# Kernel optimization log

Measured on AMD Instinct MI355X. Metric: run time of the kernel, lower is better.

## Reference

```python
import jax
import jax.numpy as jnp
from jax import lax
import numpy as np

D_MODEL = 1024
BATCH = 8
SEQ = 4096
DEPTH = 2
DEC_BATCH = 32
DEC_SEQ = 32
PAST_LEN = 1024

CHUNK = 64
N_MIXERS = 2
N_ATTN_LAYERS = (DEPTH + 1) // 2
N_DN_LAYERS = DEPTH // 2
EPS = 1e-6
F32 = jnp.float32

WINDOW = 128
WIN_CHUNKS = WINDOW // CHUNK
ATTN_CACHE = WINDOW
N_HEADS = 16
N_KV_HEADS = 4
HEAD_DIM = 64
GQA_GROUP = N_HEADS // N_KV_HEADS
ATTN_WIDTH = N_HEADS * HEAD_DIM
KV_WIDTH = N_KV_HEADS * HEAD_DIM
ATTN_IN = 2 * ATTN_WIDTH + 2 * KV_WIDTH

DN_HEADS = 8
DN_KEY_DIM = 128
DN_VAL_DIM = 128
DN_QK_WIDTH = DN_HEADS * DN_KEY_DIM
DN_V_WIDTH = DN_HEADS * DN_VAL_DIM
DN_CONV_DIM = 2 * DN_QK_WIDTH + DN_V_WIDTH
CONV_WIDTH = 4
DN_IN = DN_CONV_DIM + DN_V_WIDTH + 2 * DN_HEADS


def rmsnorm(x, g):
    xf = x.astype(F32)
    y = xf * lax.rsqrt(jnp.mean(xf * xf, axis=-1, keepdims=True) + EPS) * g.astype(F32)
    return y.astype(x.dtype)


def l2norm(x):
    return x * lax.rsqrt(jnp.sum(x * x, axis=-1, keepdims=True) + EPS)


def alibi_slopes():
    return 2.0 ** (-8.0 * jnp.arange(1, N_HEADS + 1, dtype=F32) / N_HEADS)


def sink_attention(q, k, v, q_pos, k_pos, k_valid, sinks):
    s = jnp.einsum('bnqkgd,bnskd->bnkgqs', q.astype(F32), k.astype(F32)) * (HEAD_DIM ** -0.5)
    slopes = alibi_slopes().reshape(N_KV_HEADS, GQA_GROUP, 1, 1)
    dist = jnp.abs(q_pos[:, :, None] - k_pos[:, None, :])
    s = s - slopes * dist[:, None, None]
    s = jnp.where(k_valid[:, None, None, None, :], s, -jnp.inf)
    sink = sinks.astype(F32).reshape(N_KV_HEADS, GQA_GROUP, 1, 1)
    m = jnp.maximum(jnp.max(s, axis=-1, keepdims=True), sink)
    p = jnp.exp(s - m)
    den = jnp.sum(p, axis=-1, keepdims=True) + jnp.exp(sink - m)
    return jnp.einsum('bnkgqs,bnskd->bnqkgd', p / den, v.astype(F32))


def attn_project(h, w_in):
    B, L, _ = h.shape
    q, k, v, gate = jnp.split(h @ w_in, [ATTN_WIDTH, ATTN_WIDTH + KV_WIDTH, ATTN_WIDTH + 2 * KV_WIDTH], axis=-1)
    return (q.reshape(B, L, N_KV_HEADS, GQA_GROUP, HEAD_DIM),
            k.reshape(B, L, N_KV_HEADS, HEAD_DIM),
            v.reshape(B, L, N_KV_HEADS, HEAD_DIM), gate)


def attn_prompt(h, w_in, sinks, w_out):
    B, L, _ = h.shape
    nc = L // CHUNK
    q, k, v, gate = attn_project(h, w_in)

    def band(t):
        tc = t.reshape(B, nc, CHUNK, N_KV_HEADS, HEAD_DIM)
        tp = jnp.pad(tc, ((0, 0), (WIN_CHUNKS, 0), (0, 0), (0, 0), (0, 0)))
        return jnp.concatenate([tp[:, j:j + nc] for j in range(WIN_CHUNKS + 1)], axis=2)

    qb = q.reshape(B, nc, CHUNK, N_KV_HEADS, GQA_GROUP, HEAD_DIM)
    q_pos = (jnp.arange(nc)[:, None] * CHUNK + jnp.arange(CHUNK)[None, :]).astype(F32)
    k_pos = (jnp.arange(nc)[:, None] - WIN_CHUNKS) * CHUNK + jnp.arange((WIN_CHUNKS + 1) * CHUNK)[None, :]
    o = sink_attention(qb, band(k), band(v), q_pos, k_pos.astype(F32), k_pos >= 0, sinks)
    o = o.reshape(B, L, ATTN_WIDTH).astype(h.dtype)
    y = (o * jax.nn.silu(gate)) @ w_out
    return y, k[:, L - ATTN_CACHE:], v[:, L - ATTN_CACHE:]


def attn_sample(h, cache_k, cache_v, w_in, sinks, w_out):
    B, T, _ = h.shape
    C = cache_k.shape[1]
    q, k, v, gate = attn_project(h, w_in)
    k_all = jnp.concatenate([cache_k.astype(k.dtype), k], axis=1)
    v_all = jnp.concatenate([cache_v.astype(v.dtype), v], axis=1)
    q_pos = (PAST_LEN + jnp.arange(T))[None, :].astype(F32)
    k_pos = (PAST_LEN - C + jnp.arange(C + T))[None, :].astype(F32)
    valid = jnp.ones((1, C + T), dtype=bool)
    o = sink_attention(q[:, None], k_all[:, None], v_all[:, None], q_pos, k_pos, valid, sinks)
    o = o.reshape(B, T, ATTN_WIDTH).astype(h.dtype)
    y = (o * jax.nn.silu(gate)) @ w_out
    return y, k_all[:, T:], v_all[:, T:]


def causal_conv(x, hist, w):
    L = x.shape[1]
    xp = jnp.concatenate([hist.astype(x.dtype), x], axis=1)
    y = sum(xp[:, j:j + L] * w[j] for j in range(CONV_WIDTH))
    return jax.nn.silu(y), xp[:, L:]


def gated_delta_chunked(q, k, v, g, beta, s0, chunk):
    B, L, H, dk = q.shape
    dv = v.shape[-1]
    n = L // chunk
    blk4 = lambda t: t.reshape(B, n, chunk, H, t.shape[-1]).transpose(0, 1, 3, 2, 4)
    q, k, v = blk4(q), blk4(k), blk4(v)
    g = g.reshape(B, n, chunk, H).transpose(0, 1, 3, 2)
    beta = beta.reshape(B, n, chunk, H).transpose(0, 1, 3, 2)
    gc = jnp.cumsum(g, axis=-1)
    tri = jnp.tril(jnp.ones((chunk, chunk), dtype=bool))
    strict = jnp.tril(jnp.ones((chunk, chunk), dtype=bool), -1)
    decay = jnp.exp(jnp.where(tri, gc[..., :, None] - gc[..., None, :], -jnp.inf))
    kb = k * beta[..., None]
    vb = v * beta[..., None]
    m = jnp.where(strict, jnp.einsum('bnhid,bnhjd->bnhij', kb, k) * decay, 0.0)
    a = m + jnp.eye(chunk, dtype=F32)
    rhs = jnp.concatenate([vb, kb * jnp.exp(gc)[..., None]], axis=-1)
    sol = lax.linalg.triangular_solve(a, rhs, left_side=True, lower=True, unit_diagonal=True)
    u, w = sol[..., :dv], sol[..., dv:]
    intra = jnp.where(tri, jnp.einsum('bnhid,bnhjd->bnhij', q, k) * decay, 0.0)

    def step(s, xs):
        qi, ki, ui, wi, gi, ai = xs
        v_new = ui - jnp.einsum('bhcd,bhde->bhce', wi, s)
        o = jnp.einsum('bhcd,bhde->bhce', qi * jnp.exp(gi)[..., None], s) + jnp.einsum('bhij,bhje->bhie', ai, v_new)
        g_last = gi[..., -1]
        s = s * jnp.exp(g_last)[..., None, None] + jnp.einsum(
            'bhcd,bhce->bhde', ki * jnp.exp(g_last[..., None] - gi)[..., None], v_new)
        return s, o

    xs = tuple(jnp.moveaxis(t, 1, 0) for t in (q, k, u, w, gc, intra))
    s_fin, o = lax.scan(step, s0, xs)
    o = o.transpose(1, 0, 3, 2, 4).reshape(B, L, H, dv)
    return o, s_fin


def deltanet_branch(h, conv_hist, s0, w_in, conv_w, a_log, dt_bias, norm_g, w_out):
    B, L, _ = h.shape
    qkv, z, b, a = jnp.split(h @ w_in, [DN_CONV_DIM, DN_CONV_DIM + DN_V_WIDTH, DN_CONV_DIM + DN_V_WIDTH + DN_HEADS], axis=-1)
    qkv, new_hist = causal_conv(qkv, conv_hist, conv_w)
    q, k, v = jnp.split(qkv.astype(F32), [DN_QK_WIDTH, 2 * DN_QK_WIDTH], axis=-1)
    q = l2norm(q.reshape(B, L, DN_HEADS, DN_KEY_DIM)) * (DN_KEY_DIM ** -0.5)
    k = l2norm(k.reshape(B, L, DN_HEADS, DN_KEY_DIM))
    v = v.reshape(B, L, DN_HEADS, DN_VAL_DIM)
    beta = jax.nn.sigmoid(b.astype(F32))
    g = -jnp.exp(a_log.astype(F32)) * jax.nn.softplus(a.astype(F32) + dt_bias.astype(F32))
    o, s_new = gated_delta_chunked(q, k, v, g, beta, s0.astype(F32), min(CHUNK, L))
    o = rmsnorm(o, norm_g) * jax.nn.silu(z.astype(F32).reshape(B, L, DN_HEADS, DN_VAL_DIM))
    o = o.reshape(B, L, DN_V_WIDTH).astype(h.dtype)
    return o @ w_out, new_hist, s_new.astype(s0.dtype)


def setup_inputs(seed: int = 0) -> dict:
    key = jax.random.key(seed)
    ks = jax.random.split(key, 20)
    nrm = lambda k, shape, scale: scale * jax.random.normal(k, shape, F32)
    dt = jnp.exp(jax.random.uniform(ks[15], (N_DN_LAYERS, DN_HEADS), F32, np.log(1e-3), np.log(1e-1)))
    return {
        'x_prompt': nrm(ks[0], (BATCH, SEQ, D_MODEL), 1.0),
        'x_sample': nrm(ks[1], (DEC_BATCH, DEC_SEQ, D_MODEL), 1.0),
        'cache_k': nrm(ks[2], (N_ATTN_LAYERS, DEC_BATCH, min(WINDOW, PAST_LEN), N_KV_HEADS, HEAD_DIM), 1.0),
        'cache_v': nrm(ks[3], (N_ATTN_LAYERS, DEC_BATCH, min(WINDOW, PAST_LEN), N_KV_HEADS, HEAD_DIM), 1.0),
        'state_conv': nrm(ks[4], (N_DN_LAYERS, DEC_BATCH, CONV_WIDTH - 1, DN_CONV_DIM), 1.0),
        'state_ssm': nrm(ks[5], (N_DN_LAYERS, DEC_BATCH, DN_HEADS, DN_KEY_DIM, DN_VAL_DIM), 0.1),
        'norm_g': 1.0 + nrm(ks[6], (DEPTH, D_MODEL), 0.02),
        'final_norm_g': 1.0 + nrm(ks[7], (D_MODEL,), 0.02),
        'attn_w_in': nrm(ks[8], (N_ATTN_LAYERS, D_MODEL, ATTN_IN), D_MODEL ** -0.5),
        'attn_sinks': nrm(ks[9], (N_ATTN_LAYERS, N_HEADS), 0.5),
        'attn_w_out': nrm(ks[10], (N_ATTN_LAYERS, ATTN_WIDTH, D_MODEL), ATTN_WIDTH ** -0.5),
        'dn_w_in': nrm(ks[11], (N_DN_LAYERS, D_MODEL, DN_IN), D_MODEL ** -0.5),
        'dn_conv_w': nrm(ks[12], (N_DN_LAYERS, CONV_WIDTH, DN_CONV_DIM), CONV_WIDTH ** -0.5),
        'dn_a_log': jnp.log(jax.random.uniform(ks[13], (N_DN_LAYERS, DN_HEADS), F32, 1.0, 16.0)),
        'dn_dt_bias': dt + jnp.log(-jnp.expm1(-dt)),
        'dn_norm_g': 1.0 + nrm(ks[14], (N_DN_LAYERS, DN_VAL_DIM), 0.02),
        'dn_w_out': nrm(ks[16], (N_DN_LAYERS, DN_V_WIDTH, D_MODEL), DN_V_WIDTH ** -0.5),
    }


def reference(x_prompt, x_sample, cache_k, cache_v, state_conv, state_ssm, norm_g, final_norm_g,
              attn_w_in, attn_sinks, attn_w_out, dn_w_in, dn_conv_w, dn_a_log, dn_dt_bias,
              dn_norm_g, dn_w_out):
    xp, xs = x_prompt, x_sample
    kp_l, vp_l, cp_l, sp_l = [], [], [], []
    ks_l, vs_l, cs_l, ss_l = [], [], [], []
    for i in range(DEPTH):
        hp = rmsnorm(xp, norm_g[i])
        hs = rmsnorm(xs, norm_g[i])
        j = i // N_MIXERS
        if i % N_MIXERS == 0:
            yp, kp, vp = attn_prompt(hp, attn_w_in[j], attn_sinks[j], attn_w_out[j])
            ys, kd, vd = attn_sample(hs, cache_k[j], cache_v[j], attn_w_in[j], attn_sinks[j], attn_w_out[j])
            kp_l.append(kp); vp_l.append(vp); ks_l.append(kd); vs_l.append(vd)
        else:
            hist0 = jnp.zeros((hp.shape[0], CONV_WIDTH - 1, DN_CONV_DIM), hp.dtype)
            s00 = jnp.zeros((hp.shape[0], DN_HEADS, DN_KEY_DIM, DN_VAL_DIM), state_ssm.dtype)
            yp, cp, sp = deltanet_branch(hp, hist0, s00, dn_w_in[j], dn_conv_w[j], dn_a_log[j],
                                         dn_dt_bias[j], dn_norm_g[j], dn_w_out[j])
            ys, cd, sd = deltanet_branch(hs, state_conv[j], state_ssm[j], dn_w_in[j], dn_conv_w[j],
                                         dn_a_log[j], dn_dt_bias[j], dn_norm_g[j], dn_w_out[j])
            cp_l.append(cp); sp_l.append(sp); cs_l.append(cd); ss_l.append(sd)
        xp = xp + yp
        xs = xs + ys
    y_prompt = rmsnorm(xp, final_norm_g)
    y_sample = rmsnorm(xs, final_norm_g)
    return (y_prompt, y_sample,
            jnp.stack(kp_l), jnp.stack(vp_l), jnp.stack(cp_l), jnp.stack(sp_l),
            jnp.stack(ks_l), jnp.stack(vs_l), jnp.stack(cs_l), jnp.stack(ss_l))
```

## Files before the change

### kernel.hip

```cpp
#include <hip/hip_runtime.h>
#include <hip/hip_cooperative_groups.h>
#include <cstdio>
#include <cstdint>
namespace cg = cooperative_groups;
namespace pg8 {
#define PG8_LAS __attribute__((address_space(3)))
typedef unsigned short bf16_t;
typedef short bf16x8 __attribute__((ext_vector_type(8)));
typedef float f32x4 __attribute__((ext_vector_type(4)));
typedef unsigned u32x4 __attribute__((ext_vector_type(4)));
constexpr int BM = 256, BK = 64, HALF = 128, HTB = HALF * BK * 2  , STAGE_BYTES = 8 * HTB, NXCD = 8, WGM = 8;

__host__ __device__ __forceinline__ int lds_byte(int r, int c) { const int st = (r >> 4) * 2 + (c >> 5), rr = r & 15, cc = c & 31, ob = rr * 64 + cc * 2; return st * 1024 + (ob ^ (((ob >> 9) & 1) << 5)); }
__host__ __device__ __forceinline__ void stage_rc(int b, int& R, int& C) { const int st = b / 1024, sb = b % 1024, swz = sb ^ (((sb >> 9) & 1) << 5); R = (st >> 1) * 16 + swz / 64; C = (st & 1) * 32 + (swz % 64) / 2; }
__host__ __device__ __forceinline__ int perm32(int rho) { const int n = rho >> 4, i = rho & 15; return 8 * (i >> 2) + 4 * n + (i & 3); }

struct Unit { int pm, pn; };
struct Gemm { const bf16_t* A; const bf16_t* Bt; int M, N, K; };

struct StaticOrder {
    int nM, nN, nwg, G, c;
    __host__ __device__ void init(int M, int N, int G_, int c_) { nM = M / BM; nN = N / BM; nwg = nM * nN; G = G_; c = c_; }
    __host__ __device__ bool next(int i, Unit& u) const {
        const long L = (long)i * G + c; if (L >= nwg) return false;
// ... 128 lines not shown
}

#define LAS __attribute__((address_space(3)))
typedef unsigned short bf16;
typedef short bf16x8 __attribute__((ext_vector_type(8)));
typedef float f32x4 __attribute__((ext_vector_type(4)));
typedef float f32x16 __attribute__((ext_vector_type(16)));
typedef unsigned u32x4 __attribute__((ext_vector_type(4)));
typedef unsigned u32x2 __attribute__((ext_vector_type(2)));
typedef __bf16 bf16x2_t __attribute__((ext_vector_type(2)));
typedef float f32x2_t __attribute__((ext_vector_type(2)));
#define MFMA32(a, b, c) __builtin_amdgcn_mfma_f32_32x32x16_bf16((a), (b), (c), 0, 0, 0)
#define MFMA16(a, b, c) __builtin_amdgcn_mfma_f32_16x16x32_bf16((a), (b), (c), 0, 0, 0)
#define DI __device__ __forceinline__
#define LDS_BARRIER() do { asm volatile("s_waitcnt lgkmcnt(0)" ::: "memory"); __builtin_amdgcn_s_barrier(); asm volatile("" ::: "memory"); } while (0)

constexpr int DM = 1024, MROWS = 33792, MP = 32768;
constexpr float EPS = 1e-6f;
constexpr float LOG2E = 1.4426950408889634f;
constexpr float QSCALE = 0.125f * LOG2E;
constexpr size_t O_KWP = 34603008, O_VWP = 34865152, O_CONVP = 35127296, O_SSMP = 35201024, O_KWS = 36249600, O_VWS = 37298176, O_CONVS = 38346752, O_SSMS = 38641664;
constexpr size_t MiB = 1u << 20;
constexpr size_t WS_W1T = 1 * MiB, WS_WO1T = 6 * MiB, WS_W2T = 8 * MiB, WS_WO2T = 17 * MiB, WS_BA = 19 * MiB, WS_SS1 = 22 * MiB, WS_SS2 = 22 * MiB + 512 * 1024,
                 WS_HALO = 23 * MiB, WS_SCAL = 33 * MiB, WS_XN = 40 * MiB  , WS_BIG = 110 * MiB  , WS_OG = 374 * MiB, WS_KT = 440 * MiB, WS_END = 508 * MiB;
constexpr int LDS_BYTES = 143360;

DI unsigned pk2(float lo, float hi) { f32x2_t v = {lo, hi}; bf16x2_t b = __builtin_convertvector(v, bf16x2_t); return __builtin_bit_cast(unsigned, b); }
DI float bflo(unsigned u) { return __builtin_bit_cast(float, u << 16); }
DI float bfhi(unsigned u) { return __builtin_bit_cast(float, u & 0xffff0000u); }
DI float bf2f(bf16 u) { return __builtin_bit_cast(float, (unsigned)u << 16); }
DI bf16 f2bf(float f) { return (bf16)(pk2(f, 0.f) & 0xffffu); }
DI int crow(int i, int h) { return (i & 3) + 8 * (i >> 2) + 4 * h; }
DI float fexp2(float x) { return __builtin_amdgcn_exp2f(x); }
DI float silu(float x) { return x / (1.f + __expf(-x)); }
DI float wave_sum(float v) {
#pragma unroll
    for (int o = 1; o < 64; o <<= 1) v += __shfl_xor(v, o);
    return v;
}
DI u32x4 pack8f(const float* p) { u32x4 r; r.x = pk2(p[0], p[1]); r.y = pk2(p[2], p[3]); r.z = pk2(p[4], p[5]); r.w = pk2(p[6], p[7]); return r; }
DI u32x4 ld8f_bf(const float* p) { const f32x4 a = *(const f32x4*)p, b = *(const f32x4*)(p + 4); u32x4 r; r.x = pk2(a.x, a.y); r.y = pk2(a.z, a.w); r.z = pk2(b.x, b.y); r.w = pk2(b.z, b.w); return r; }

#define XB_TMO      128
#define XB_XCNT(j)  (256  + 64 * (j))
#define XB_XSUB(j)  (1280 + 64 * (j))
#define XB_XGEN(j)  (2304 + 64 * (j))
#define XB_TOP      3328
#define XB_TOPGEN   3392
#define XCD_BAR_WORDS 3456
#define XB_SPIN_CAP (1u << 18)

__device__ __forceinline__ unsigned xb_ld(unsigned* p)              { return __hip_atomic_load(p, __ATOMIC_RELAXED, __HIP_MEMORY_SCOPE_AGENT); }
__device__ __forceinline__ unsigned xb_add(unsigned* p, unsigned v) { return __hip_atomic_fetch_add(p, v, __ATOMIC_RELAXED, __HIP_MEMORY_SCOPE_AGENT); }
__device__ __forceinline__ unsigned xb_xcc_id() { return (unsigned)__builtin_amdgcn_s_getreg((3 << 11) | 20) & 0xFu; }
#define XB_SPIN(cond, bar) do { unsigned _sp = 0; while (cond) { __builtin_amdgcn_s_sleep(1); \
    if ((++_sp & 255u) == 0u) { if (xb_ld(&(bar)[XB_TMO])) break; if (_sp > XB_SPIN_CAP) { atomicAdd(&(bar)[XB_TMO], 1u); break; } } } } while (0)

struct XcdBarrier {
    unsigned* bar; unsigned x;
    volatile LAS unsigned* st;
};

__device__ __forceinline__ XcdBarrier xcd_barrier_post(unsigned* bar, volatile LAS unsigned* st) {
    XcdBarrier b; b.bar = bar; b.x = xb_xcc_id(); b.st = st;
    if (threadIdx.x == 0) (void)xb_add(&bar[XB_XCNT(b.x)], 1u);
    return b;
}
// ... 300 lines not shown
            continue;
        }
        const int h = sub / 3, sec = sub % 3;
        const int g = lane >> 4, cl = lane & 15;
        const int col = sec * 1024 + h * 128 + 8 * cl;
        const size_t R0 = (size_t)64 * ch + 16 * g;
        u32x4 xin[19];
#pragma unroll
        for (int i = 0; i < 16; ++i) xin[3 + i] = *(const u32x4*)(DNP + (R0 + i) * 4096 + col);
        if (ch < 512) {
            if (g > 0) {
#pragma unroll
                for (int i = 0; i < 3; ++i) xin[i] = *(const u32x4*)(DNP + (R0 - 3 + i) * 4096 + col);
            } else if ((ch & 63) == 0) { xin[0] = zero4(); xin[1] = zero4(); xin[2] = zero4(); }
            else {
#pragma unroll
                for (int i = 0; i < 3; ++i) xin[i] = *(const u32x4*)(HALO + ((size_t)(ch - 1) * 3 + i) * 3072 + col);
            }
        } else {
            if (g & 1) {
#pragma unroll
                for (int i = 0; i < 3; ++i) xin[i] = *(const u32x4*)(DNP + (R0 - 3 + i) * 4096 + col);
            } else { const int sb = 2 * (ch - 512) + (g >> 1);
#pragma unroll
                for (int i = 0; i < 3; ++i) xin[i] = ld8f_bf(state_conv + ((size_t)sb * 3 + i) * 3072 + col);
            }
        }
        float wv[4][8];
#pragma unroll
        for (int j = 0; j < 4; ++j) { const f32x4 w0 = *(const f32x4*)(conv_w + (size_t)j * 3072 + col), w1 = *(const f32x4*)(conv_w + (size_t)j * 3072 + col + 4);
            wv[j][0] = w0.x; wv[j][1] = w0.y; wv[j][2] = w0.z; wv[j][3] = w0.w; wv[j][4] = w1.x; wv[j][5] = w1.y; wv[j][6] = w1.z; wv[j][7] = w1.w; }
        asm volatile("s_waitcnt vmcnt(0)" ::: "memory");
        const int clp = cl & 3, pos0 = 32 * (cl >> 2) + 16 * (clp & 1) + 4 * (clp >> 1);
#pragma unroll
        for (int i = 0; i < 16; ++i) {
            float y[8]; float ssq = 0.f;
#pragma unroll
            for (int e = 0; e < 8; ++e) { float t = wv[0][e] * bfe(xin[i], e) + wv[1][e] * bfe(xin[i + 1], e) + wv[2][e] * bfe(xin[i + 2], e) + wv[3][e] * bfe(xin[i + 3], e);
                t = silu(t); y[e] = t; ssq += t * t; }
            if (sec < 2) {
                ssq += __shfl_xor(ssq, 1); ssq += __shfl_xor(ssq, 2); ssq += __shfl_xor(ssq, 4); ssq += __shfl_xor(ssq, 8);
                const float scl = rsqrtf(ssq + EPS) * (sec == 0 ? 0.08838834764831845f : 1.f);
                u32x2 lo, hi; lo.x = pk2(y[0] * scl, y[1] * scl); lo.y = pk2(y[2] * scl, y[3] * scl); hi.x = pk2(y[4] * scl, y[5] * scl); hi.y = pk2(y[6] * scl, y[7] * scl);
                bf16* dst = DNP + (R0 + i) * 4096 + sec * 1024 + h * 128 + pos0;
                *(u32x2*)dst = lo; *(u32x2*)(dst + 8) = hi;
            } else {
                *(u32x4*)(DNP + (R0 + i) * 4096 + col) = pack8f(y);
            }
        }
    }
}


template <int I, int J4> DI void fs_cols(float& acc, float (&T)[64], const LAS float* Ms) {
    if constexpr (4 * J4 < I) {
        const f32x4 m = *(const LAS f32x4*)(Ms + I * 64 + 4 * J4);
        if constexpr (4 * J4 + 0 < I) acc -= m[0] * T[4 * J4 + 0];
        if constexpr (4 * J4 + 1 < I) acc -= m[1] * T[4 * J4 + 1];
        if constexpr (4 * J4 + 2 < I) acc -= m[2] * T[4 * J4 + 2];
        if constexpr (4 * J4 + 3 < I) acc -= m[3] * T[4 * J4 + 3];
        fs_cols<I, J4 + 1>(acc, T, Ms);
    }
}
template <int I> DI void fs_all(float (&T)[64], const LAS float* Ms, int lane) {
    if constexpr (I < 64) {
        float acc = (lane == I) ? 1.f : 0.f;
        fs_cols<I, 0>(acc, T, Ms);
        T[I] = acc;
        fs_all<I + 1>(T, Ms, lane);
    }
}
template <int I> DI void tb_store(float (&T)[64], LAS bf16* TbI, int lane, float betal) {
    if constexpr (I < 64) { TbI[I * 64 + lane] = f2bf(T[I] * betal); tb_store<I + 1>(T, TbI, lane, betal); }
}
DI void dn_prep_phase(const Args& a, LAS unsigned char* lds, int lane, int w) {
    const bf16* DNP = (const bf16*)(a.ws + WS_BIG); const float* BA = (const float*)(a.ws + WS_BA);
    unsigned char* TBI = a.ws + WS_XN; unsigned char* KTG = a.ws + WS_KT; float* SCAL = (float*)(a.ws + WS_SCAL);
    LAS float* Ms = (LAS float*)(lds + w * 17408);
    LAS bf16* TbI = (LAS bf16*)Ms; LAS bf16* InI = TbI + 4096; LAS bf16* Kl = (LAS bf16*)Ms;
    const int gw = blockIdx.x * 8 + w, NGW = gridDim.x * 8;
// ... 40 lines not shown
#pragma unroll
        for (int i = 0; i < 16; ++i) {
            InI[crow(i, hh) * 64 + r] = f2bf(in00[i]); InI[crow(i, hh) * 64 + 32 + r] = 0;
            InI[(32 + crow(i, hh)) * 64 + r] = f2bf(in10[i]); InI[(32 + crow(i, hh)) * 64 + 32 + r] = f2bf(in11[i]);
        }
        const int row = lane & 15, quad = lane >> 4;
#pragma unroll
        for (int f = 0; f < 8; ++f) {
            const int i = 16 * (f >> 1) + row, c0 = 32 * (f & 1) + 4 * quad;
            const u32x2 tlo = *(const LAS u32x2*)(TbI + i * 64 + c0), thi = *(const LAS u32x2*)(TbI + i * 64 + c0 + 16);
            *(u32x4*)(TBI + (size_t)uid * 16384 + (size_t)(f * 64 + lane) * 16) = (u32x4){tlo.x, tlo.y, thi.x, thi.y};
            const u32x2 ilo = *(const LAS u32x2*)(InI + i * 64 + c0), ihi = *(const LAS u32x2*)(InI + i * 64 + c0 + 16);
            *(u32x4*)(TBI + (size_t)uid * 16384 + 8192 + (size_t)(f * 64 + lane) * 16) = (u32x4){ilo.x, ilo.y, ihi.x, ihi.y};
        }
#pragma unroll
        for (int i = 0; i < 16; ++i) { const int id = lane + 64 * i, rr = id >> 4, c16 = id & 15;
            const u32x4 v = (rr < nv) ? *(const u32x4*)(kbase + (size_t)rr * 4096 + 8 * c16) : zero4();
            *(LAS u32x4*)(Kl + rr * 136 + 8 * c16) = v; }
#pragma unroll
        for (int f = 0; f < 16; ++f) {
            const int dk = 16 * (f >> 1) + row, dkp = dk & 31, pos = (dk & ~31) + 8 * ((dkp >> 2) & 3) + 4 * (dkp >> 4) + (dkp & 3);
            u32x4 o;
#pragma unroll
            for (int j2 = 0; j2 < 4; ++j2) { const int tok = 32 * (f & 1) + 16 * (j2 >> 1) + 4 * quad + 2 * (j2 & 1);
                o[j2] = (unsigned)Kl[tok * 136 + pos] | ((unsigned)Kl[(tok + 1) * 136 + pos] << 16); }
            *(u32x4*)(KTG + (size_t)uid * 16384 + (size_t)(f * 64 + lane) * 16) = o;
        }
        const float gl = __shfl(gcl, 63);
        SCAL[(size_t)uid * 256 + lane] = __expf(gcl); SCAL[(size_t)uid * 256 + 64 + lane] = __expf(gl - gcl);
        if (lane == 0) SCAL[(size_t)uid * 256 + 128] = __expf(gl);
    }
}

constexpr int SC_K = 0, SC_Q = 17408, SC_V = 34816, SC_Z = 52224, SC_TB = 69632, SC_IN = 77824, SC_KT = 86016, SC_SC = 102400, SC_RED = 103424;
DI void dn_scan_phase(const Args& a, LAS unsigned char* lds, int tid, int lane, int w) {
    const bf16* DNP = (const bf16*)(a.ws + WS_BIG); const unsigned char* TBI = a.ws + WS_XN; const unsigned char* KTG = a.ws + WS_KT; const float* SCAL = (const float*)(a.ws + WS_SCAL);
    bf16* OG = (bf16*)(a.ws + WS_OG); const float* state_ssm = a.in[5]; const float* ng = a.in[15];
    const float ngc = ng[16 * w + (lane & 15)];
    for (int job = blockIdx.x; job < 320; job += gridDim.x) {
        int h, nsteps, nv; size_t Rbase; int uid0, ustep; float* sout; f32x4 S[8];
        if (job < 64) { const int b = job >> 3; h = job & 7; nsteps = 64; nv = 64; Rbase = (size_t)b * 4096; uid0 = b * 512 + h; ustep = 8; sout = a.out + O_SSMP + (size_t)(b * 8 + h) * 16384;
#pragma unroll
            for (int t = 0; t < 8; ++t) S[t] = (f32x4){0.f, 0.f, 0.f, 0.f};
        } else { const int s = job - 64, sb = s >> 3; h = s & 7; nsteps = 1; nv = 32; Rbase = (size_t)MP + 32 * sb; uid0 = 4096 + s; ustep = 0; sout = a.out + O_SSMS + (size_t)(sb * 8 + h) * 16384;
            const float* sin = state_ssm + (size_t)(sb * 8 + h) * 16384; const int quad = lane >> 4, dvc = 16 * w + (lane & 15);
#pragma unroll
            for (int t = 0; t < 8; ++t)
#pragma unroll
                for (int i = 0; i < 4; ++i) S[t][i] = sin[(size_t)(16 * t + 4 * quad + i) * 128 + dvc];
        }
        u32x4 pf[12]; float pfs = 0.f;
#define SCAN_PREFETCH(n) do { const size_t R0_ = Rbase + (size_t)64 * (n); const int uid_ = uid0 + ustep * (n); \
            _Pragma("unroll") for (int i_ = 0; i_ < 2; ++i_) { const int id_ = tid + 512 * i_, rr_ = id_ >> 4, c16_ = id_ & 15; const bool ok_ = rr_ < nv; \
                const bf16* src_ = DNP + (R0_ + rr_) * 4096 + h * 128 + 8 * c16_; \
                pf[i_] = ok_ ? *(const u32x4*)(src_ + 1024) : zero4(); pf[2 + i_] = ok_ ? *(const u32x4*)(src_) : zero4(); \
                pf[4 + i_] = ok_ ? *(const u32x4*)(src_ + 2048) : zero4(); pf[6 + i_] = ok_ ? *(const u32x4*)(src_ + 3072) : zero4(); \
                pf[10 + i_] = *(const u32x4*)(KTG + (size_t)uid_ * 16384 + (size_t)id_ * 16); } \
            pf[8] = *(const u32x4*)(TBI + (size_t)uid_ * 16384 + (size_t)tid * 16); pf[9] = *(const u32x4*)(TBI + (size_t)uid_ * 16384 + 8192 + (size_t)tid * 16); \
            if (tid < 132) pfs = SCAL[(size_t)uid_ * 256 + tid]; } while (0)
        SCAN_PREFETCH(0);
        for (int n = 0; n < nsteps; ++n) {
            asm volatile("" : "+v"(lane), "+v"(tid));
            const int col = lane & 15, quad = lane >> 4, dvc = 16 * w + col;
            LDS_BARRIER();
#pragma unroll
            for (int i = 0; i < 2; ++i) { const int id = tid + 512 * i, rr = id >> 4, c16 = id & 15; const int off = rr * 272 + c16 * 16;
                *(LAS u32x4*)(lds + SC_K + off) = pf[i]; *(LAS u32x4*)(lds + SC_Q + off) = pf[2 + i]; *(LAS u32x4*)(lds + SC_V + off) = pf[4 + i]; *(LAS u32x4*)(lds + SC_Z + off) = pf[6 + i];
                *(LAS u32x4*)(lds + SC_KT + id * 16) = pf[10 + i]; }
            *(LAS u32x4*)(lds + SC_TB + tid * 16) = pf[8]; *(LAS u32x4*)(lds + SC_IN + tid * 16) = pf[9];
            if (tid < 132) *(LAS float*)(lds + SC_SC + tid * 4) = pfs;
            LDS_BARRIER();
            if (n + 1 < nsteps) SCAN_PREFETCH(n + 1);
            bf16x8 sB[4];
#pragma unroll
            for (int ks = 0; ks < 4; ++ks) { u32x4 p; p.x = pk2(S[2 * ks][0], S[2 * ks][1]); p.y = pk2(S[2 * ks][2], S[2 * ks][3]); p.z = pk2(S[2 * ks + 1][0], S[2 * ks + 1][1]); p.w = pk2(S[2 * ks + 1][2], S[2 * ks + 1][3]); sB[ks] = __builtin_bit_cast(bf16x8, p); }
            f32x4 kS[4], qS[4];
#pragma unroll
            for (int mt = 0; mt < 4; ++mt) { kS[mt] = (f32x4){0.f, 0.f, 0.f, 0.f}; qS[mt] = (f32x4){0.f, 0.f, 0.f, 0.f};
#pragma unroll
                for (int ks = 0; ks < 4; ++ks) { const int off = (16 * mt + col) * 272 + 64 * ks + 16 * quad;
                    const bf16x8 ka = *(const LAS bf16x8*)(lds + SC_K + off), qa = *(const LAS bf16x8*)(lds + SC_Q + off);
                    kS[mt] = MFMA16(ka, sB[ks], kS[mt]); qS[mt] = MFMA16(qa, sB[ks], qS[mt]); } }
            f32x4 ev[4], dv[4], rr4[4];
#pragma unroll
            for (int mt = 0; mt < 4; ++mt) { ev[mt] = *(const LAS f32x4*)(lds + SC_SC + (16 * mt + 4 * quad) * 4); dv[mt] = *(const LAS f32x4*)(lds + SC_SC + (64 + 16 * mt + 4 * quad) * 4);
#pragma unroll
                for (int i = 0; i < 4; ++i) { const float vv = bf2f(*(const LAS bf16*)(lds + SC_V + (16 * mt + 4 * quad + i) * 272 + dvc * 2)); rr4[mt][i] = vv - ev[mt][i] * kS[mt][i]; } }
            const float gam = *(const LAS float*)(lds + SC_SC + 128 * 4);
            bf16x8 rB[2];
#pragma unroll
            for (int k2 = 0; k2 < 2; ++k2) { u32x4 p; p.x = pk2(rr4[2 * k2][0], rr4[2 * k2][1]); p.y = pk2(rr4[2 * k2][2], rr4[2 * k2][3]); p.z = pk2(rr4[2 * k2 + 1][0], rr4[2 * k2 + 1][1]); p.w = pk2(rr4[2 * k2 + 1][2], rr4[2 * k2 + 1][3]); rB[k2] = __builtin_bit_cast(bf16x8, p); }
            f32x4 vn[4];
#pragma unroll
            for (int mt = 0; mt < 4; ++mt) { vn[mt] = (f32x4){0.f, 0.f, 0.f, 0.f};
#pragma unroll
                for (int k2 = 0; k2 < 2; ++k2) { if (k2 == 1 && mt < 2) continue; const bf16x8 ta = *(const LAS bf16x8*)(lds + SC_TB + ((mt * 2 + k2) * 64 + lane) * 16); vn[mt] = MFMA16(ta, rB[k2], vn[mt]); } }
            bf16x8 vB[2], vdB[2];
#pragma unroll
            for (int k2 = 0; k2 < 2; ++k2) { u32x4 p, q;
                p.x = pk2(vn[2 * k2][0], vn[2 * k2][1]); p.y = pk2(vn[2 * k2][2], vn[2 * k2][3]); p.z = pk2(vn[2 * k2 + 1][0], vn[2 * k2 + 1][1]); p.w = pk2(vn[2 * k2 + 1][2], vn[2 * k2 + 1][3]);
                q.x = pk2(vn[2 * k2][0] * dv[2 * k2][0], vn[2 * k2][1] * dv[2 * k2][1]); q.y = pk2(vn[2 * k2][2] * dv[2 * k2][2], vn[2 * k2][3] * dv[2 * k2][3]);
                q.z = pk2(vn[2 * k2 + 1][0] * dv[2 * k2 + 1][0], vn[2 * k2 + 1][1] * dv[2 * k2 + 1][1]); q.w = pk2(vn[2 * k2 + 1][2] * dv[2 * k2 + 1][2], vn[2 * k2 + 1][3] * dv[2 * k2 + 1][3]);
                vB[k2] = __builtin_bit_cast(bf16x8, p); vdB[k2] = __builtin_bit_cast(bf16x8, q); }
            f32x4 o[4];
#pragma unroll
            for (int mt = 0; mt < 4; ++mt) { o[mt] = ev[mt] * qS[mt];
#pragma unroll
                for (int k2 = 0; k2 < 2; ++k2) { if (k2 == 1 && mt < 2) continue; const bf16x8 ia = *(const LAS bf16x8*)(lds + SC_IN + ((mt * 2 + k2) * 64 + lane) * 16); o[mt] = MFMA16(ia, vB[k2], o[mt]); } }
#pragma unroll
            for (int t = 0; t < 8; ++t) { S[t] = S[t] * gam;
#pragma unroll
                for (int k2 = 0; k2 < 2; ++k2) { const bf16x8 kt = *(const LAS bf16x8*)(lds + SC_KT + ((t * 2 + k2) * 64 + lane) * 16); S[t] = MFMA16(kt, vdB[k2], S[t]); } }
            f32x4 ssq[4];
#pragma unroll
            for (int mt = 0; mt < 4; ++mt) { ssq[mt] = o[mt] * o[mt];
#pragma unroll
                for (int i = 0; i < 4; ++i) { float s = ssq[mt][i]; s += __shfl_xor(s, 1); s += __shfl_xor(s, 2); s += __shfl_xor(s, 4); s += __shfl_xor(s, 8); ssq[mt][i] = s; }
                if (col == 0) *(LAS f32x4*)(lds + SC_RED + (w * 64 + 16 * mt + 4 * quad) * 4) = ssq[mt]; }
            LDS_BARRIER();
            const size_t R0 = Rbase + (size_t)64 * n;
#pragma unroll
            for (int mt = 0; mt < 4; ++mt) { f32x4 tot = (f32x4){0.f, 0.f, 0.f, 0.f};
#pragma unroll
                for (int ww = 0; ww < 8; ++ww) tot += *(const LAS f32x4*)(lds + SC_RED + (ww * 64 + 16 * mt + 4 * quad) * 4);
#pragma unroll
                for (int i = 0; i < 4; ++i) { const int tok = 16 * mt + 4 * quad + i;
                    const float z = bf2f(*(const LAS bf16*)(lds + SC_Z + tok * 272 + dvc * 2));
                    const float ov = o[mt][i] * rsqrtf(tot[i] * (1.f / 128.f) + EPS) * ngc * silu(z);
                    if (tok < nv) OG[(R0 + tok) * 1024 + h * 128 + dvc] = f2bf(ov); } }
        }
        const int quad = lane >> 4, dvc = 16 * w + (lane & 15);
#pragma unroll
        for (int t = 0; t < 8; ++t)
#pragma unroll
            for (int i = 0; i < 4; ++i) sout[(size_t)(16 * t + 4 * quad + i) * 128 + dvc] = S[t][i];
    }
    __syncthreads();
#undef SCAN_PREFETCH
}

DI void final_norm_phase(const Args& a, int lane, int w) {
    const float* gf = a.in[7]; const float* ss2 = (const float*)(a.ws + WS_SS2);
    const int gw = blockIdx.x * 8 + w, NGW = gridDim.x * 8;
    f32x4 gv[4];
#pragma unroll
    for (int j = 0; j < 4; ++j) gv[j] = *(const f32x4*)(gf + 4 * lane + 256 * j);
    for (int m = gw; m < MROWS; m += NGW) {
        float* yr = a.out + (size_t)m * DM; const float rs = rsqrtf(ss2[m] * (1.f / DM) + EPS);
#pragma unroll
        for (int j = 0; j < 4; ++j) { f32x4 v = *(const f32x4*)(yr + 4 * lane + 256 * j); v = v * rs * gv[j]; *(f32x4*)(yr + 4 * lane + 256 * j) = v; }
    }
}

#ifndef N_PHASES
#define N_PHASES 10
#endif
__global__ void __launch_bounds__(512, 2) mega_fwd(Args a, int ph_lo, int ph_hi, int coop) {
    extern __shared__ __attribute__((aligned(16))) unsigned char lds_raw[];
    LAS unsigned char* lds = (LAS unsigned char*)lds_raw;
    const int tid = threadIdx.x, lane = tid & 63, w = __builtin_amdgcn_readfirstlane(tid >> 6);
    cg::grid_group grid = cg::this_grid();
    unsigned* barw = (unsigned*)a.ws;
    volatile LAS unsigned* bst = (volatile LAS unsigned*)(lds + LDS_BYTES - 64);
    if (tid < 16) bst[tid] = 0u;
    if (coop && blockIdx.x == 0) for (int i = tid; i < XCD_BAR_WORDS; i += 512) barw[i] = 0u;
    __syncthreads();
    XcdBarrier xbar; xbar.bar = barw; xbar.x = 0; xbar.st = bst;
    bf16* XN = (bf16*)(a.ws + WS_XN); bf16* BIG = (bf16*)(a.ws + WS_BIG); bf16* OG = (bf16*)(a.ws + WS_OG);
    float* ss1 = (float*)(a.ws + WS_SS1); float* ss2 = (float*)(a.ws + WS_SS2);
#ifndef PH_MASK
#define PH_MASK 0x3ff
// ... 66 lines not shown
```

Before: 1.728 ms.

## Warp-specialize DeltaNet scan into compute and loader/epilogue wave groups

Splits the delta-rule scan block into four compute waves, each holding two column tiles of the state, and four producer waves. The producer waves prefetch the next chunk into LDS and run the gated RMSNorm epilogue for the previous chunk from a double-buffered LDS output tile. The conv phase now writes V in a transposed-friendly layout, and SiLU/rsqrt switch to fast hardware intrinsics. This is meant to overlap global loads and the epilogue with the serial MFMA recurrence, at the cost of halving the waves doing the scan math and adding more register pressure per compute wave.

```diff
diff --git a/kernel.hip b/kernel.hip
--- a/kernel.hip
+++ b/kernel.hip
@@ -184,7 +184,8 @@
 DI bf16 f2bf(float f) { return (bf16)(pk2(f, 0.f) & 0xffffu); }
 DI int crow(int i, int h) { return (i & 3) + 8 * (i >> 2) + 4 * h; }
 DI float fexp2(float x) { return __builtin_amdgcn_exp2f(x); }
-DI float silu(float x) { return x / (1.f + __expf(-x)); }
+DI float silu(float x) { return x * __builtin_amdgcn_rcpf(1.f + __builtin_amdgcn_exp2f(-1.4426950408889634f * x)); }
+DI float frsq(float x) { return __builtin_amdgcn_rsqf(x); }
 DI float wave_sum(float v) {
 #pragma unroll
     for (int o = 1; o < 64; o <<= 1) v += __shfl_xor(v, o);
@@ -551,6 +552,7 @@
             wv[j][0] = w0.x; wv[j][1] = w0.y; wv[j][2] = w0.z; wv[j][3] = w0.w; wv[j][4] = w1.x; wv[j][5] = w1.y; wv[j][6] = w1.z; wv[j][7] = w1.w; }
         asm volatile("s_waitcnt vmcnt(0)" ::: "memory");
         const int clp = cl & 3, pos0 = 32 * (cl >> 2) + 16 * (clp & 1) + 4 * (clp >> 1);
+        unsigned vp[4][4];
 #pragma unroll
         for (int i = 0; i < 16; ++i) {
             float y[8]; float ssq = 0.f;
@@ -559,12 +561,21 @@
                 t = silu(t); y[e] = t; ssq += t * t; }
             if (sec < 2) {
                 ssq += __shfl_xor(ssq, 1); ssq += __shfl_xor(ssq, 2); ssq += __shfl_xor(ssq, 4); ssq += __shfl_xor(ssq, 8);
-                const float scl = rsqrtf(ssq + EPS) * (sec == 0 ? 0.08838834764831845f : 1.f);
+                const float scl = frsq(ssq + EPS) * (sec == 0 ? 0.08838834764831845f : 1.f);
                 u32x2 lo, hi; lo.x = pk2(y[0] * scl, y[1] * scl); lo.y = pk2(y[2] * scl, y[3] * scl); hi.x = pk2(y[4] * scl, y[5] * scl); hi.y = pk2(y[6] * scl, y[7] * scl);
                 bf16* dst = DNP + (R0 + i) * 4096 + sec * 1024 + h * 128 + pos0;
                 *(u32x2*)dst = lo; *(u32x2*)(dst + 8) = hi;
             } else {
-                *(u32x4*)(DNP + (R0 + i) * 4096 + col) = pack8f(y);
+                const u32x4 pk = pack8f(y);
+                vp[i & 3][0] = pk.x; vp[i & 3][1] = pk.y; vp[i & 3][2] = pk.z; vp[i & 3][3] = pk.w;
+                if ((i & 3) == 3) {
+                    bf16* dst = DNP + ((size_t)64 * ch + 4 * (4 * g + (i >> 2)) + (cl >> 2)) * 4096 + 2048 + h * 128 + (cl & 3) * 32;
+#pragma unroll
+                    for (int j = 0; j < 4; ++j) { u32x4 o;
+                        o.x = (vp[0][j] & 0xffffu) | (vp[1][j] << 16); o.y = (vp[2][j] & 0xffffu) | (vp[3][j] << 16);
+                        o.z = (vp[0][j] >> 16) | (vp[1][j] & 0xffff0000u); o.w = (vp[2][j] >> 16) | (vp[3][j] & 0xffff0000u);
+                        *(u32x4*)(dst + 8 * j) = o; }
+                }
             }
         }
     }
@@ -671,111 +682,153 @@
     }
 }
 
-constexpr int SC_K = 0, SC_Q = 17408, SC_V = 34816, SC_Z = 52224, SC_TB = 69632, SC_IN = 77824, SC_KT = 86016, SC_SC = 102400, SC_RED = 103424;
+constexpr int SC_K = 0, SC_Q = 17408, SC_V = 34816, SC_TB = 52224, SC_IN = 60416, SC_KT = 68608, SC_SC = 84992, SC_OB = 86016, SC_OBSZ = 17408;
+#define RAW_BARRIER() do { asm volatile("s_waitcnt lgkmcnt(0)" ::: "memory"); __builtin_amdgcn_s_barrier(); asm volatile("" ::: "memory"); } while (0)
 DI void dn_scan_phase(const Args& a, LAS unsigned char* lds, int tid, int lane, int w) {
     const bf16* DNP = (const bf16*)(a.ws + WS_BIG); const unsigned char* TBI = a.ws + WS_XN; const unsigned char* KTG = a.ws + WS_KT; const float* SCAL = (const float*)(a.ws + WS_SCAL);
     bf16* OG = (bf16*)(a.ws + WS_OG); const float* state_ssm = a.in[5]; const float* ng = a.in[15];
-    const float ngc = ng[16 * w + (lane & 15)];
     for (int job = blockIdx.x; job < 320; job += gridDim.x) {
-        int h, nsteps, nv; size_t Rbase; int uid0, ustep; float* sout; f32x4 S[8];
-        if (job < 64) { const int b = job >> 3; h = job & 7; nsteps = 64; nv = 64; Rbase = (size_t)b * 4096; uid0 = b * 512 + h; ustep = 8; sout = a.out + O_SSMP + (size_t)(b * 8 + h) * 16384;
-#pragma unroll
-            for (int t = 0; t < 8; ++t) S[t] = (f32x4){0.f, 0.f, 0.f, 0.f};
-        } else { const int s = job - 64, sb = s >> 3; h = s & 7; nsteps = 1; nv = 32; Rbase = (size_t)MP + 32 * sb; uid0 = 4096 + s; ustep = 0; sout = a.out + O_SSMS + (size_t)(sb * 8 + h) * 16384;
-            const float* sin = state_ssm + (size_t)(sb * 8 + h) * 16384; const int quad = lane >> 4, dvc = 16 * w + (lane & 15);
-#pragma unroll
-            for (int t = 0; t < 8; ++t)
-#pragma unroll
-                for (int i = 0; i < 4; ++i) S[t][i] = sin[(size_t)(16 * t + 4 * quad + i) * 128 + dvc];
-        }
-        u32x4 pf[12]; float pfs = 0.f;
+        int h, nsteps, nv; size_t Rbase; int uid0, ustep; float* sout; const float* sin = nullptr;
+        if (job < 64) { const int b = job >> 3; h = job & 7; nsteps = 64; nv = 64; Rbase = (size_t)b * 4096; uid0 = b * 512 + h; ustep = 8; sout = a.out + O_SSMP + (size_t)(b * 8 + h) * 16384; }
+        else { const int s = job - 64, sb = s >> 3; h = s & 7; nsteps = 1; nv = 32; Rbase = (size_t)MP + 32 * sb; uid0 = 4096 + s; ustep = 0; sout = a.out + O_SSMS + (size_t)(sb * 8 + h) * 16384; sin = state_ssm + (size_t)(sb * 8 + h) * 16384; }
+        if (w < 4) {
+            f32x4 S[2][8];
+            { const int col = lane & 15, quad = lane >> 4;
+#pragma unroll
+              for (int nt = 0; nt < 2; ++nt)
+#pragma unroll
+                for (int t = 0; t < 8; ++t)
+#pragma unroll
+                    for (int i = 0; i < 4; ++i) S[nt][t][i] = sin ? sin[(size_t)(16 * t + 4 * quad + i) * 128 + 32 * w + 16 * nt + col] : 0.f; }
+            for (int n = 0; n < nsteps; ++n) {
+                asm volatile("" : "+v"(lane));
+                const int col = lane & 15, quad = lane >> 4;
+                RAW_BARRIER();
+                RAW_BARRIER();
+                bf16x8 sB[2][4];
+#pragma unroll
+                for (int nt = 0; nt < 2; ++nt)
+#pragma unroll
+                    for (int ks = 0; ks < 4; ++ks) { u32x4 p; p.x = pk2(S[nt][2 * ks][0], S[nt][2 * ks][1]); p.y = pk2(S[nt][2 * ks][2], S[nt][2 * ks][3]); p.z = pk2(S[nt][2 * ks + 1][0], S[nt][2 * ks + 1][1]); p.w = pk2(S[nt][2 * ks + 1][2], S[nt][2 * ks + 1][3]); sB[nt][ks] = __builtin_bit_cast(bf16x8, p); }
+                f32x4 kS[2][4], qS[2][4];
+#pragma unroll
+                for (int mt = 0; mt < 4; ++mt) {
+#pragma unroll
+                    for (int nt = 0; nt < 2; ++nt) { kS[nt][mt] = (f32x4){0.f, 0.f, 0.f, 0.f}; qS[nt][mt] = (f32x4){0.f, 0.f, 0.f, 0.f}; }
+#pragma unroll
+                    for (int ks = 0; ks < 4; ++ks) { const int off = (16 * mt + col) * 272 + 64 * ks + 16 * quad;
+                        const bf16x8 ka = *(const LAS bf16x8*)(lds + SC_K + off), qa = *(const LAS bf16x8*)(lds + SC_Q + off);
+#pragma unroll
+                        for (int nt = 0; nt < 2; ++nt) { kS[nt][mt] = MFMA16(ka, sB[nt][ks], kS[nt][mt]); qS[nt][mt] = MFMA16(qa, sB[nt][ks], qS[nt][mt]); } }
+                }
+#define EVL(mt) (*(const LAS f32x4*)(lds + SC_SC + (16 * (mt) + 4 * quad) * 4))
+#define DVL(mt) (*(const LAS f32x4*)(lds + SC_SC + (64 + 16 * (mt) + 4 * quad) * 4))
+                const float gam = *(const LAS float*)(lds + SC_SC + 128 * 4);
+                bf16x8 vB[2][2], vdB[2][2];
+#pragma unroll
+                for (int nt = 0; nt < 2; ++nt) {
+                    f32x4 rr4[4];
+#pragma unroll
+                    for (int mt = 0; mt < 4; ++mt) { const u32x2 vv = *(const LAS u32x2*)(lds + SC_V + (4 * (4 * mt + quad) + w) * 272 + (16 * nt + col) * 8); const f32x4 ev = EVL(mt);
+                        rr4[mt][0] = bflo(vv.x) - ev[0] * kS[nt][mt][0]; rr4[mt][1] = bfhi(vv.x) - ev[1] * kS[nt][mt][1];
+                        rr4[mt][2] = bflo(vv.y) - ev[2] * kS[nt][mt][2]; rr4[mt][3] = bfhi(vv.y) - ev[3] * kS[nt][mt][3]; }
+                    bf16x8 rB[2];
+#pragma unroll
+                    for (int k2 = 0; k2 < 2; ++k2) { u32x4 p; p.x = pk2(rr4[2 * k2][0], rr4[2 * k2][1]); p.y = pk2(rr4[2 * k2][2], rr4[2 * k2][3]); p.z = pk2(rr4[2 * k2 + 1][0], rr4[2 * k2 + 1][1]); p.w = pk2(rr4[2 * k2 + 1][2], rr4[2 * k2 + 1][3]); rB[k2] = __builtin_bit_cast(bf16x8, p); }
+                    f32x4 vn[4];
+#pragma unroll
+                    for (int mt = 0; mt < 4; ++mt) { vn[mt] = (f32x4){0.f, 0.f, 0.f, 0.f};
+#pragma unroll
+                        for (int k2 = 0; k2 < 2; ++k2) { if (k2 == 1 && mt < 2) continue; const bf16x8 ta = *(const LAS bf16x8*)(lds + SC_TB + ((mt * 2 + k2) * 64 + lane) * 16); vn[mt] = MFMA16(ta, rB[k2], vn[mt]); } }
+#pragma unroll
+                    for (int k2 = 0; k2 < 2; ++k2) { u32x4 p, q; f32x4 dv[4]; dv[2 * k2] = DVL(2 * k2); dv[2 * k2 + 1] = DVL(2 * k2 + 1);
+                        p.x = pk2(vn[2 * k2][0], vn[2 * k2][1]); p.y = pk2(vn[2 * k2][2], vn[2 * k2][3]); p.z = pk2(vn[2 * k2 + 1][0], vn[2 * k2 + 1][1]); p.w = pk2(vn[2 * k2 + 1][2], vn[2 * k2 + 1][3]);
+                        q.x = pk2(vn[2 * k2][0] * dv[2 * k2][0], vn[2 * k2][1] * dv[2 * k2][1]); q.y = pk2(vn[2 * k2][2] * dv[2 * k2][2], vn[2 * k2][3] * dv[2 * k2][3]);
+                        q.z = pk2(vn[2 * k2 + 1][0] * dv[2 * k2 + 1][0], vn[2 * k2 + 1][1] * dv[2 * k2 + 1][1]); q.w = pk2(vn[2 * k2 + 1][2] * dv[2 * k2 + 1][2], vn[2 * k2 + 1][3] * dv[2 * k2 + 1][3]);
+                        vB[nt][k2] = __builtin_bit_cast(bf16x8, p); vdB[nt][k2] = __builtin_bit_cast(bf16x8, q); }
+                }
+                LAS bf16* OB = (LAS bf16*)(lds + SC_OB + (n & 1) * SC_OBSZ);
+#pragma unroll
+                for (int mt = 0; mt < 4; ++mt) {
+                    f32x4 o[2];
+#pragma unroll
+                    for (int nt = 0; nt < 2; ++nt) o[nt] = EVL(mt) * qS[nt][mt];
+#pragma unroll
+                    for (int k2 = 0; k2 < 2; ++k2) { if (k2 == 1 && mt < 2) continue; const bf16x8 ia = *(const LAS bf16x8*)(lds + SC_IN + ((mt * 2 + k2) * 64 + lane) * 16);
+#pragma unroll
+                        for (int nt = 0; nt < 2; ++nt) o[nt] = MFMA16(ia, vB[nt][k2], o[nt]); }
+#pragma unroll
+                    for (int nt = 0; nt < 2; ++nt)
+#pragma unroll
+                        for (int i = 0; i < 4; ++i) OB[(16 * mt + 4 * quad + i) * 136 + 32 * w + 16 * nt + col] = f2bf(o[nt][i]);
+                }
+#pragma unroll
+                for (int t = 0; t < 8; ++t) {
+#pragma unroll
+                    for (int nt = 0; nt < 2; ++nt) S[nt][t] = S[nt][t] * gam;
+#pragma unroll
+                    for (int k2 = 0; k2 < 2; ++k2) { const bf16x8 kt = *(const LAS bf16x8*)(lds + SC_KT + ((t * 2 + k2) * 64 + lane) * 16);
+#pragma unroll
+                        for (int nt = 0; nt < 2; ++nt) S[nt][t] = MFMA16(kt, vdB[nt][k2], S[nt][t]); } }
+            }
+            RAW_BARRIER();
+            { const int col = lane & 15, quad = lane >> 4;
+#pragma unroll
+              for (int nt = 0; nt < 2; ++nt)
+#pragma unroll
+                for (int t = 0; t < 8; ++t)
+#pragma unroll
+                    for (int i = 0; i < 4; ++i) sout[(size_t)(16 * t + 4 * quad + i) * 128 + 32 * w + 16 * nt + col] = S[nt][t][i]; }
+        } else {
+            int ht = tid - 256;
+            u32x4 pf[20]; float pfs = 0.f; u32x4 zr[4];
 #define SCAN_PREFETCH(n) do { const size_t R0_ = Rbase + (size_t)64 * (n); const int uid_ = uid0 + ustep * (n); \
-            _Pragma("unroll") for (int i_ = 0; i_ < 2; ++i_) { const int id_ = tid + 512 * i_, rr_ = id_ >> 4, c16_ = id_ & 15; const bool ok_ = rr_ < nv; \
-                const bf16* src_ = DNP + (R0_ + rr_) * 4096 + h * 128 + 8 * c16_; \
-                pf[i_] = ok_ ? *(const u32x4*)(src_ + 1024) : zero4(); pf[2 + i_] = ok_ ? *(const u32x4*)(src_) : zero4(); \
-                pf[4 + i_] = ok_ ? *(const u32x4*)(src_ + 2048) : zero4(); pf[6 + i_] = ok_ ? *(const u32x4*)(src_ + 3072) : zero4(); \
-                pf[10 + i_] = *(const u32x4*)(KTG + (size_t)uid_ * 16384 + (size_t)id_ * 16); } \
-            pf[8] = *(const u32x4*)(TBI + (size_t)uid_ * 16384 + (size_t)tid * 16); pf[9] = *(const u32x4*)(TBI + (size_t)uid_ * 16384 + 8192 + (size_t)tid * 16); \
-            if (tid < 132) pfs = SCAL[(size_t)uid_ * 256 + tid]; } while (0)
-        SCAN_PREFETCH(0);
-        for (int n = 0; n < nsteps; ++n) {
-            asm volatile("" : "+v"(lane), "+v"(tid));
-            const int col = lane & 15, quad = lane >> 4, dvc = 16 * w + col;
-            LDS_BARRIER();
-#pragma unroll
-            for (int i = 0; i < 2; ++i) { const int id = tid + 512 * i, rr = id >> 4, c16 = id & 15; const int off = rr * 272 + c16 * 16;
-                *(LAS u32x4*)(lds + SC_K + off) = pf[i]; *(LAS u32x4*)(lds + SC_Q + off) = pf[2 + i]; *(LAS u32x4*)(lds + SC_V + off) = pf[4 + i]; *(LAS u32x4*)(lds + SC_Z + off) = pf[6 + i];
-                *(LAS u32x4*)(lds + SC_KT + id * 16) = pf[10 + i]; }
-            *(LAS u32x4*)(lds + SC_TB + tid * 16) = pf[8]; *(LAS u32x4*)(lds + SC_IN + tid * 16) = pf[9];
-            if (tid < 132) *(LAS float*)(lds + SC_SC + tid * 4) = pfs;
-            LDS_BARRIER();
-            if (n + 1 < nsteps) SCAN_PREFETCH(n + 1);
-            bf16x8 sB[4];
-#pragma unroll
-            for (int ks = 0; ks < 4; ++ks) { u32x4 p; p.x = pk2(S[2 * ks][0], S[2 * ks][1]); p.y = pk2(S[2 * ks][2], S[2 * ks][3]); p.z = pk2(S[2 * ks + 1][0], S[2 * ks + 1][1]); p.w = pk2(S[2 * ks + 1][2], S[2 * ks + 1][3]); sB[ks] = __builtin_bit_cast(bf16x8, p); }
-            f32x4 kS[4], qS[4];
-#pragma unroll
-            for (int mt = 0; mt < 4; ++mt) { kS[mt] = (f32x4){0.f, 0.f, 0.f, 0.f}; qS[mt] = (f32x4){0.f, 0.f, 0.f, 0.f};
-#pragma unroll
-                for (int ks = 0; ks < 4; ++ks) { const int off = (16 * mt + col) * 272 + 64 * ks + 16 * quad;
-                    const bf16x8 ka = *(const LAS bf16x8*)(lds + SC_K + off), qa = *(const LAS bf16x8*)(lds + SC_Q + off);
-                    kS[mt] = MFMA16(ka, sB[ks], kS[mt]); qS[mt] = MFMA16(qa, sB[ks], qS[mt]); } }
-            f32x4 ev[4], dv[4], rr4[4];
-#pragma unroll
-            for (int mt = 0; mt < 4; ++mt) { ev[mt] = *(const LAS f32x4*)(lds + SC_SC + (16 * mt + 4 * quad) * 4); dv[mt] = *(const LAS f32x4*)(lds + SC_SC + (64 + 16 * mt + 4 * quad) * 4);
-#pragma unroll
-                for (int i = 0; i < 4; ++i) { const float vv = bf2f(*(const LAS bf16*)(lds + SC_V + (16 * mt + 4 * quad + i) * 272 + dvc * 2)); rr4[mt][i] = vv - ev[mt][i] * kS[mt][i]; } }
-            const float gam = *(const LAS float*)(lds + SC_SC + 128 * 4);
-            bf16x8 rB[2];
-#pragma unroll
-            for (int k2 = 0; k2 < 2; ++k2) { u32x4 p; p.x = pk2(rr4[2 * k2][0], rr4[2 * k2][1]); p.y = pk2(rr4[2 * k2][2], rr4[2 * k2][3]); p.z = pk2(rr4[2 * k2 + 1][0], rr4[2 * k2 + 1][1]); p.w = pk2(rr4[2 * k2 + 1][2], rr4[2 * k2 + 1][3]); rB[k2] = __builtin_bit_cast(bf16x8, p); }
-            f32x4 vn[4];
-#pragma unroll
-            for (int mt = 0; mt < 4; ++mt) { vn[mt] = (f32x4){0.f, 0.f, 0.f, 0.f};
-#pragma unroll
-                for (int k2 = 0; k2 < 2; ++k2) { if (k2 == 1 && mt < 2) continue; const bf16x8 ta = *(const LAS bf16x8*)(lds + SC_TB + ((mt * 2 + k2) * 64 + lane) * 16); vn[mt] = MFMA16(ta, rB[k2], vn[mt]); } }
-            bf16x8 vB[2], vdB[2];
-#pragma unroll
-            for (int k2 = 0; k2 < 2; ++k2) { u32x4 p, q;
-                p.x = pk2(vn[2 * k2][0], vn[2 * k2][1]); p.y = pk2(vn[2 * k2][2], vn[2 * k2][3]); p.z = pk2(vn[2 * k2 + 1][0], vn[2 * k2 + 1][1]); p.w = pk2(vn[2 * k2 + 1][2], vn[2 * k2 + 1][3]);
-                q.x = pk2(vn[2 * k2][0] * dv[2 * k2][0], vn[2 * k2][1] * dv[2 * k2][1]); q.y = pk2(vn[2 * k2][2] * dv[2 * k2][2], vn[2 * k2][3] * dv[2 * k2][3]);
-                q.z = pk2(vn[2 * k2 + 1][0] * dv[2 * k2 + 1][0], vn[2 * k2 + 1][1] * dv[2 * k2 + 1][1]); q.w = pk2(vn[2 * k2 + 1][2] * dv[2 * k2 + 1][2], vn[2 * k2 + 1][3] * dv[2 * k2 + 1][3]);
-                vB[k2] = __builtin_bit_cast(bf16x8, p); vdB[k2] = __builtin_bit_cast(bf16x8, q); }
-            f32x4 o[4];
-#pragma unroll
-            for (int mt = 0; mt < 4; ++mt) { o[mt] = ev[mt] * qS[mt];
-#pragma unroll
-                for (int k2 = 0; k2 < 2; ++k2) { if (k2 == 1 && mt < 2) continue; const bf16x8 ia = *(const LAS bf16x8*)(lds + SC_IN + ((mt * 2 + k2) * 64 + lane) * 16); o[mt] = MFMA16(ia, vB[k2], o[mt]); } }
-#pragma unroll
-            for (int t = 0; t < 8; ++t) { S[t] = S[t] * gam;
-#pragma unroll
-                for (int k2 = 0; k2 < 2; ++k2) { const bf16x8 kt = *(const LAS bf16x8*)(lds + SC_KT + ((t * 2 + k2) * 64 + lane) * 16); S[t] = MFMA16(kt, vdB[k2], S[t]); } }
-            f32x4 ssq[4];
-#pragma unroll
-            for (int mt = 0; mt < 4; ++mt) { ssq[mt] = o[mt] * o[mt];
-#pragma unroll
-                for (int i = 0; i < 4; ++i) { float s = ssq[mt][i]; s += __shfl_xor(s, 1); s += __shfl_xor(s, 2); s += __shfl_xor(s, 4); s += __shfl_xor(s, 8); ssq[mt][i] = s; }
-                if (col == 0) *(LAS f32x4*)(lds + SC_RED + (w * 64 + 16 * mt + 4 * quad) * 4) = ssq[mt]; }
-            LDS_BARRIER();
-            const size_t R0 = Rbase + (size_t)64 * n;
-#pragma unroll
-            for (int mt = 0; mt < 4; ++mt) { f32x4 tot = (f32x4){0.f, 0.f, 0.f, 0.f};
-#pragma unroll
-                for (int ww = 0; ww < 8; ++ww) tot += *(const LAS f32x4*)(lds + SC_RED + (ww * 64 + 16 * mt + 4 * quad) * 4);
-#pragma unroll
-                for (int i = 0; i < 4; ++i) { const int tok = 16 * mt + 4 * quad + i;
-                    const float z = bf2f(*(const LAS bf16*)(lds + SC_Z + tok * 272 + dvc * 2));
-                    const float ov = o[mt][i] * rsqrtf(tot[i] * (1.f / 128.f) + EPS) * ngc * silu(z);
-                    if (tok < nv) OG[(R0 + tok) * 1024 + h * 128 + dvc] = f2bf(ov); } }
-        }
-        const int quad = lane >> 4, dvc = 16 * w + (lane & 15);
-#pragma unroll
-        for (int t = 0; t < 8; ++t)
-#pragma unroll
-            for (int i = 0; i < 4; ++i) sout[(size_t)(16 * t + 4 * quad + i) * 128 + dvc] = S[t][i];
-    }
-    __syncthreads();
+                _Pragma("unroll") for (int i_ = 0; i_ < 4; ++i_) { const int id_ = ht + 256 * i_, rr_ = id_ >> 4, c16_ = id_ & 15; const bool ok_ = rr_ < nv; \
+                    const bf16* src_ = DNP + (R0_ + rr_) * 4096 + h * 128 + 8 * c16_; \
+                    pf[i_] = ok_ ? *(const u32x4*)(src_ + 1024) : zero4(); pf[4 + i_] = ok_ ? *(const u32x4*)(src_) : zero4(); pf[8 + i_] = ok_ ? *(const u32x4*)(src_ + 2048) : zero4(); \
+                    pf[12 + i_] = *(const u32x4*)(KTG + (size_t)uid_ * 16384 + (size_t)id_ * 16); } \
+                _Pragma("unroll") for (int i_ = 0; i_ < 2; ++i_) { pf[16 + i_] = *(const u32x4*)(TBI + (size_t)uid_ * 16384 + (size_t)(ht + 256 * i_) * 16); pf[18 + i_] = *(const u32x4*)(TBI + (size_t)uid_ * 16384 + 8192 + (size_t)(ht + 256 * i_) * 16); } \
+                if (ht < 132) pfs = SCAL[(size_t)uid_ * 256 + ht]; } while (0)
+#define SCAN_ZLOAD(n) do { const bf16* zs_ = DNP + (Rbase + (size_t)64 * (n) + (ht >> 2)) * 4096 + 3072 + h * 128 + 32 * (ht & 3); const bool okz_ = (ht >> 2) < nv; \
+                  _Pragma("unroll") for (int j_ = 0; j_ < 4; ++j_) zr[j_] = okz_ ? *(const u32x4*)(zs_ + 8 * j_) : zero4(); } while (0)
+#define SCAN_EPILOGUE(n) do { const LAS bf16* OB_ = (const LAS bf16*)(lds + SC_OB + ((n) & 1) * SC_OBSZ) + (ht >> 2) * 136 + 32 * (ht & 3); \
+                u32x4 ov_[4]; float ss_ = 0.f; \
+                _Pragma("unroll") for (int j_ = 0; j_ < 4; ++j_) { ov_[j_] = *(const LAS u32x4*)(OB_ + 8 * j_); \
+                    _Pragma("unroll") for (int e_ = 0; e_ < 4; ++e_) { const float x0_ = bflo(ov_[j_][e_]), x1_ = bfhi(ov_[j_][e_]); ss_ += x0_ * x0_ + x1_ * x1_; } } \
+                ss_ += __shfl_xor(ss_, 1); ss_ += __shfl_xor(ss_, 2); \
+                const float rs_ = frsq(ss_ * (1.f / 128.f) + EPS); \
+                if ((ht >> 2) < nv) { bf16* od_ = OG + (Rbase + (size_t)64 * (n) + (ht >> 2)) * 1024 + h * 128 + 32 * (ht & 3); \
+                    _Pragma("unroll") for (int j_ = 0; j_ < 4; ++j_) { u32x4 o_; \
+                        _Pragma("unroll") for (int e_ = 0; e_ < 4; ++e_) { const float g0_ = ngv[j_ * 8 + 2 * e_], g1_ = ngv[j_ * 8 + 2 * e_ + 1]; \
+                            o_[e_] = pk2(bflo(ov_[j_][e_]) * rs_ * g0_ * silu(bflo(zr[j_][e_])), bfhi(ov_[j_][e_]) * rs_ * g1_ * silu(bfhi(zr[j_][e_]))); } \
+                        *(u32x4*)(od_ + 8 * j_) = o_; } } } while (0)
+            float ngv[32];
+#pragma unroll
+            for (int j = 0; j < 8; ++j) { const f32x4 g4 = *(const f32x4*)(ng + 32 * (ht & 3) + 4 * j); ngv[4 * j] = g4.x; ngv[4 * j + 1] = g4.y; ngv[4 * j + 2] = g4.z; ngv[4 * j + 3] = g4.w; }
+            SCAN_PREFETCH(0);
+            for (int nn = 0; nn < nsteps; ++nn) {
+                asm volatile("" : "+v"(ht));
+                RAW_BARRIER();
+#pragma unroll
+                for (int i = 0; i < 4; ++i) { const int id = ht + 256 * i, rr = id >> 4, c16 = id & 15; const int off = rr * 272 + c16 * 16;
+                    *(LAS u32x4*)(lds + SC_K + off) = pf[i]; *(LAS u32x4*)(lds + SC_Q + off) = pf[4 + i]; *(LAS u32x4*)(lds + SC_V + off) = pf[8 + i];
+                    *(LAS u32x4*)(lds + SC_KT + id * 16) = pf[12 + i]; }
+#pragma unroll
+                for (int i = 0; i < 2; ++i) { *(LAS u32x4*)(lds + SC_TB + (ht + 256 * i) * 16) = pf[16 + i]; *(LAS u32x4*)(lds + SC_IN + (ht + 256 * i) * 16) = pf[18 + i]; }
+                if (ht < 132) *(LAS float*)(lds + SC_SC + ht * 4) = pfs;
+                RAW_BARRIER();
+                if (nn + 1 < nsteps) SCAN_PREFETCH(nn + 1);
+                if (nn >= 1) SCAN_EPILOGUE(nn - 1);
+                SCAN_ZLOAD(nn);
+            }
+            RAW_BARRIER();
+            SCAN_EPILOGUE(nsteps - 1);
 #undef SCAN_PREFETCH
+#undef SCAN_ZLOAD
+#undef SCAN_EPILOGUE
+        }
+        __syncthreads();
+    }
 }
 
 DI void final_norm_phase(const Args& a, int lane, int w) {
```

Measured after the change: 1.460 ms. -15.5%, faster.
